# Performance work log

Hardware: AMD Instinct MI355X
Metric: run time of the kernel (lower is better)

## Reference

```python
"""Hybrid decoder layer: parallel head groups (Hymba-style) combining a causal
Conformer convolution module and causal differential attention with ALiBi,
each branch gated Mamba-style by a SiLU path, with sandwich RMSNorm.

Inputs:  x (BATCH, SEQ, D_MODEL) float32, plus per-layer parameters stacked on a
leading DEPTH axis.
Output:  (BATCH, SEQ, D_MODEL) float32.
"""
import math
import jax, jax.numpy as jnp
from jax import lax
import numpy as np

D_MODEL = 1024
BATCH = 8
SEQ = 4096
DEPTH = 1

MIX_WIDTH = D_MODEL
CONV_WIDTH = MIX_WIDTH // 2
CONV_KERNEL = 31
DIFF_WIDTH = MIX_WIDTH - CONV_WIDTH
DIFF_HEADS = 4
DIFF_VDIM = DIFF_WIDTH // DIFF_HEADS
DIFF_QKDIM = DIFF_VDIM // 2
Q_BLOCK = 128
RMS_EPS = 1e-6
LN_EPS = 1e-5
COL_GLU = 2 * CONV_WIDTH
COL_CGATE = CONV_WIDTH
COL_Q = DIFF_WIDTH
COL_K = DIFF_WIDTH
COL_V = DIFF_WIDTH
COL_DGATE = DIFF_WIDTH
IN_COLS = COL_GLU + COL_CGATE + COL_Q + COL_K + COL_V + COL_DGATE


def rmsnorm(x, g, eps=RMS_EPS):
    xf = x.astype(jnp.float32)
    y = xf * lax.rsqrt(jnp.mean(xf * xf, axis=-1, keepdims=True) + eps)
    return (y * g.astype(jnp.float32)).astype(x.dtype)


def layernorm(x, g, b, eps=LN_EPS):
    xf = x.astype(jnp.float32)
    mu = jnp.mean(xf, axis=-1, keepdims=True)
    var = jnp.mean(jnp.square(xf - mu), axis=-1, keepdims=True)
    y = (xf - mu) * lax.rsqrt(var + eps)
    return (y * g.astype(jnp.float32) + b.astype(jnp.float32)).astype(x.dtype)


def lambda_init_for(layer_idx):
    return 0.8 - 0.6 * math.exp(-0.3 * layer_idx)


def alibi_slopes(n_heads):
    return jnp.exp2(-8.0 * (jnp.arange(n_heads, dtype=jnp.float32) + 1.0) / n_heads)


def conformer_conv_branch(u, dw_w, dw_b, ln_g, ln_b, pw_w, pw_b):
    a, b = jnp.split(u, 2, axis=-1)
    h = a * jax.nn.sigmoid(b)
    c = h.shape[-1]
    rhs = dw_w[:, None, :]
    h = lax.conv_general_dilated(
        h, rhs.astype(h.dtype), window_strides=(1,),
        padding=[(CONV_KERNEL - 1, 0)],
        dimension_numbers=("NWC", "WIO", "NWC"),
        feature_group_count=c) + dw_b
    h = layernorm(h, ln_g, ln_b)
    h = jax.nn.silu(h)
    return jnp.einsum("bsc,ce->bse", h, pw_w) + pw_b


def diff_attention(q, k, v, lam, slopes):
    B, S, H = q.shape[0], q.shape[1], q.shape[2]
    nblk = S // Q_BLOCK
    scale = DIFF_QKDIM ** -0.5
    qb = q.reshape(B, nblk, Q_BLOCK, H, 2, DIFF_QKDIM).transpose(1, 0, 2, 3, 4, 5)
    kpos = jnp.arange(S)

    def one_block(args):
        qi, blk = args
        qpos = blk * Q_BLOCK + jnp.arange(Q_BLOCK)
        dist = (qpos[:, None] - kpos[None, :]).astype(jnp.float32)
        bias = jnp.where(dist[None] >= 0, -slopes[:, None, None] * dist[None], -jnp.inf)
        s = jnp.einsum("bqhcd,bkhcd->bhcqk", qi, k).astype(jnp.float32) * scale
        p = jax.nn.softmax(s + bias[None, :, None], axis=-1)
        a = p[:, :, 0] - lam * p[:, :, 1]
        return jnp.einsum("bhqk,bkhe->bqhe", a.astype(v.dtype), v)

    out = lax.map(one_block, (qb, jnp.arange(nblk)))
    return out.transpose(1, 0, 2, 3, 4).reshape(B, S, H, DIFF_VDIM)


def setup_inputs(seed: int = 0) -> dict:
    key = jax.random.key(seed)
    ks = jax.random.split(key, 20)
    f32 = jnp.float32
    L = DEPTH
    nrm = lambda k, shape, s: (jax.random.normal(k, shape, f32) * s)
    return {
        "x": jax.random.normal(ks[0], (BATCH, SEQ, D_MODEL), f32),
        "pre_norm_g": 1.0 + nrm(ks[1], (L, D_MODEL), 0.02),
        "w_in": nrm(ks[2], (L, D_MODEL, IN_COLS), D_MODEL ** -0.5),
        "conv_dw_w": nrm(ks[3], (L, CONV_KERNEL, CONV_WIDTH), CONV_KERNEL ** -0.5),
        "conv_dw_b": nrm(ks[4], (L, CONV_WIDTH), 0.02),
        "conv_ln_g": 1.0 + nrm(ks[5], (L, CONV_WIDTH), 0.02),
        "conv_ln_b": nrm(ks[6], (L, CONV_WIDTH), 0.02),
        "conv_pw_w": nrm(ks[7], (L, CONV_WIDTH, CONV_WIDTH), CONV_WIDTH ** -0.5),
        "conv_pw_b": nrm(ks[8], (L, CONV_WIDTH), 0.02),
        "lambda_q1": nrm(ks[9], (L, DIFF_QKDIM), 0.1),
        "lambda_k1": nrm(ks[10], (L, DIFF_QKDIM), 0.1),
        "lambda_q2": nrm(ks[11], (L, DIFF_QKDIM), 0.1),
        "lambda_k2": nrm(ks[12], (L, DIFF_QKDIM), 0.1),
        "diff_subln_g": 1.0 + nrm(ks[13], (L, DIFF_VDIM), 0.02),
        "w_out": nrm(ks[14], (L, MIX_WIDTH, D_MODEL), MIX_WIDTH ** -0.5),
        "post_norm_g": 1.0 + nrm(ks[15], (L, D_MODEL), 0.02),
    }


def reference(x, pre_norm_g, w_in, conv_dw_w, conv_dw_b, conv_ln_g, conv_ln_b,
              conv_pw_w, conv_pw_b, lambda_q1, lambda_k1, lambda_q2, lambda_k2,
              diff_subln_g, w_out, post_norm_g):
    B, S, _ = x.shape
    slopes = alibi_slopes(DIFF_HEADS)
    split_at = np.cumsum([COL_GLU, COL_CGATE, COL_Q, COL_K, COL_V])
    h = x
    for i in range(DEPTH):
        lam_init = lambda_init_for(i)
        xn = rmsnorm(h, pre_norm_g[i])
        z = jnp.einsum("bsd,dc->bsc", xn, w_in[i])
        u_glu, g_conv, q, k, v, g_diff = jnp.split(z, split_at, axis=-1)

        y_conv = conformer_conv_branch(u_glu, conv_dw_w[i], conv_dw_b[i], conv_ln_g[i],
                                       conv_ln_b[i], conv_pw_w[i], conv_pw_b[i])
        y_conv = y_conv * jax.nn.silu(g_conv)

        qh = q.reshape(B, S, DIFF_HEADS, 2, DIFF_QKDIM)
        kh = k.reshape(B, S, DIFF_HEADS, 2, DIFF_QKDIM)
        vh = v.reshape(B, S, DIFF_HEADS, DIFF_VDIM)
        lq1 = lambda_q1[i].astype(jnp.float32); lk1 = lambda_k1[i].astype(jnp.float32)
        lq2 = lambda_q2[i].astype(jnp.float32); lk2 = lambda_k2[i].astype(jnp.float32)
        lam = jnp.exp(jnp.sum(lq1 * lk1)) - jnp.exp(jnp.sum(lq2 * lk2)) + lam_init
        o = diff_attention(qh, kh, vh, lam, slopes)
        o = rmsnorm(o, diff_subln_g[i]) * (1.0 - lam_init)
        y_diff = o.reshape(B, S, DIFF_WIDTH) * jax.nn.silu(g_diff)

        y = jnp.concatenate([y_conv, y_diff], axis=-1)
        y = jnp.einsum("bsc,cd->bsd", y, w_out[i])
        h = h + rmsnorm(y, post_norm_g[i])
    return h
```

## Files before the change

kernel.hip:

```cpp
#include <hip/hip_runtime.h>
#include <hip/hip_cooperative_groups.h>
#include <cstdio>
#include <cstdint>
namespace cg = cooperative_groups;
__device__ __forceinline__ int lane_id_asm() { int l; asm volatile("v_mbcnt_lo_u32_b32 %0, -1, 0\n\tv_mbcnt_hi_u32_b32 %0, -1, %0" : "=v"(l)); return l; }
namespace pg8 {
#define PG8_LAS __attribute__((address_space(3)))
typedef unsigned short bf16_t;
typedef short bf16x8 __attribute__((ext_vector_type(8)));
typedef float f32x4 __attribute__((ext_vector_type(4)));
typedef unsigned u32x4 __attribute__((ext_vector_type(4)));
constexpr int BM = 256, BK = 64, HALF = 128, HTB = HALF * BK * 2  , STAGE_BYTES = 8 * HTB, NXCD = 8, WGM = 8;

__host__ __device__ __forceinline__ int lds_byte(int r, int c) { const int st = (r >> 4) * 2 + (c >> 5), rr = r & 15, cc = c & 31, ob = rr * 64 + cc * 2; return st * 1024 + (ob ^ (((ob >> 9) & 1) << 5)); }
__host__ __device__ __forceinline__ void stage_rc(int b, int& R, int& C) { const int st = b / 1024, sb = b % 1024, swz = sb ^ (((sb >> 9) & 1) << 5); R = (st >> 1) * 16 + swz / 64; C = (st & 1) * 32 + (swz % 64) / 2; }
__host__ __device__ __forceinline__ int perm32(int rho) { const int n = rho >> 4, i = rho & 15; return 8 * (i >> 2) + 4 * n + (i & 3); }

struct Unit { int pm, pn; };
struct Gemm { const bf16_t* A; const bf16_t* Bt; int M, N, K; };

struct StaticOrder {
    int nM, nN, nwg, G, c;
    __host__ __device__ void init(int M, int N, int G_, int c_) { nM = M / BM; nN = N / BM; nwg = nM * nN; G = G_; c = c_; }
    __host__ __device__ bool next(int i, Unit& u) const {
// ... 551 lines not shown
    GAPB(o[1]=__builtin_amdgcn_mfma_f32_32x32x16_bf16(PAFI(PI,3),VFR(5),o[1],0,0,0), (void)0, C1,sb,10, PO##3,1); \
    GAPB(o[2]=__builtin_amdgcn_mfma_f32_32x32x16_bf16(PAFI(PI,3),VFR(6),o[2],0,0,0), (void)0, C1,sb,12, PO##3,2); \
    GAPB(o[3]=__builtin_amdgcn_mfma_f32_32x32x16_bf16(PAFI(PI,3),VFR(7),o[3],0,0,0), (void)0, C1,sb,14, PO##3,3); \
    l_reg+=sa+c32*sb; \
    }while(0)
  int t=1;
  #undef CMASK
  #define CMASK(P0,P1,t) do{}while(0)
  for(;t+5<NT;t+=2){
    STEP2(pwA,pwB,t,true,true,true);     WAIT_BAR(3); ROT();
    STEP2(pwB,pwA,t+1,true,true,true);   WAIT_BAR(3); ROT();
  }
  #undef CMASK
  #define CMASK(P0,P1,t) do{int jb_=(t)-(NT-4); if(jb_>=0)cmask(P0,P1,jb_,qrel,hi);}while(0)
  #define ENDW(tt) do{ if((tt)+3<NT){WAIT_BAR(3);} else if((tt)+2<NT){WAIT_BAR(2);} else {WAIT_BAR(0);} }while(0)
  for(;t+1<NT;t+=2){
    STEP2(pwA,pwB,t,(t+3<NT),(t+1<NT),(t+1<NT));       ENDW(t);   ROT();
    STEP2(pwB,pwA,t+1,(t+4<NT),(t+2<NT),(t+2<NT));     ENDW(t+1); ROT();
  }
  STEP2(pwA,pwB,NT-1,false,false,false);
  { const int vb=(int)(unsigned)(unsigned long)(vp0+2*sl_cur);
    #pragma unroll
    for(int d0=0;d0<4;++d0){s16x4 lo[4],hh[4];
      #pragma unroll
      for(int ks=0;ks<4;++ks){
        asm volatile("ds_read_b64_tr_b16 %0,%1 offset:%c2":"=&v"(lo[ks]):"v"(vb),"i"(d0*4096+ks*1024):"memory");
        asm volatile("ds_read_b64_tr_b16 %0,%1 offset:%c2":"=&v"(hh[ks]):"v"(vb),"i"(d0*4096+ks*1024+512):"memory");}
      asm volatile("s_waitcnt lgkmcnt(0)":::"memory");SBAR();
      #define PK(k) (bf16x8){lo[k][0],lo[k][1],lo[k][2],lo[k][3],hh[k][0],hh[k][1],hh[k][2],hh[k][3]}
      o[d0]=__builtin_amdgcn_mfma_f32_32x32x16_bf16(PAFI(pwB,0),PK(0),o[d0],0,0,0);
      o[d0]=__builtin_amdgcn_mfma_f32_32x32x16_bf16(PAFI(pwB,1),PK(1),o[d0],0,0,0);
      o[d0]=__builtin_amdgcn_mfma_f32_32x32x16_bf16(PAFI(pwB,2),PK(2),o[d0],0,0,0);
      o[d0]=__builtin_amdgcn_mfma_f32_32x32x16_bf16(PAFI(pwB,3),PK(3),o[d0],0,0,0);
      #undef PK
    } }
  {auto rr=__builtin_amdgcn_permlane32_swap(__float_as_uint(l_reg),__float_as_uint(l_reg),false,false);l_reg=__uint_as_float(rr[0])+__uint_as_float(rr[1]);}
  if(hi==0)wsf[32+r32]=l_reg;
  asm volatile("s_waitcnt lgkmcnt(0)\n\ts_barrier":::"memory");
  float rli[16];
  #pragma unroll
  for(int r=0;r<16;++r)rli[r]=__builtin_amdgcn_rcpf(wsf[32+crow(r,hi)]);
  bf16*Ow=Oh+(rowbase+q0+wid*QBLK)*OP;
  { bf16*stg=(bf16*)(shm)+wid*4096;
    #pragma unroll
    for(int r=0;r<16;++r){const int orow=crow(r,hi);
      #pragma unroll
      for(int d0=0;d0<4;++d0)stg[orow*128+d0*32+r32]=__float2bfloat16(o[d0][r]*rli[r]);}
    asm volatile("s_waitcnt lgkmcnt(0)":::"memory");
    #pragma unroll
    for(int i=0;i<8;++i){const int row=i*4+(lane>>4),ch=lane&15; const u32x4 v=*(const u32x4*)(stg+row*128+ch*8); ATTN_STORE16(Ow+(long)row*OP+ch*8,v);} }
  asm volatile("s_waitcnt lgkmcnt(0)\n\ts_barrier":::"memory");
  #undef DMA_K
  #undef DMA_V
  #undef DMA_V0
  #undef DMA_V1
  #undef CMASK
  #undef ROT
  #undef PKW
  #undef EX
  #undef PIN
  #undef PAFI
  #undef VFR
  #undef VRD
  #undef KSL
  #undef GAPQ
  #undef GAPN
  #undef GAPB
  #undef STEP2
  #undef ENDW
}
#undef SBAR
#undef WAIT_BAR
}

constexpr int NWAVES = 8;
constexpr int M = 32768, DMODEL = 1024, NIN = 3584, SEQL = 4096;
constexpr size_t MiB = 1u << 20;
constexpr size_t WS_ROWSS = 0;
constexpr size_t WS_WIN = 2 * MiB, WS_WO = 10 * MiB, WS_PW = 12 * MiB;
constexpr size_t WS_XN = 16 * MiB, WS_O = WS_XN;
constexpr size_t WS_HG = 80 * MiB, WS_CG = 112 * MiB, WS_Q = 144 * MiB, WS_K = 176 * MiB, WS_V = 208 * MiB, WS_DG = 240 * MiB, WS_U = 272 * MiB;
constexpr size_t WS_Y = 304 * MiB, WS_Y2 = 368 * MiB, WS_END = 432 * MiB;
constexpr int RING_BYTES = 131072, LDS_BYTES = 147456, LDSCTL_OFF = RING_BYTES;
constexpr size_t WS_BAR = 512 * 1024, WS_BAR_BYTES = 16384;
constexpr int NMAX_WORD = 3600, QCTR_WORD = 3712;
#define GAS __attribute__((address_space(1)))
#define LAS __attribute__((address_space(3)))
typedef unsigned short bf16;
typedef unsigned v4u __attribute__((ext_vector_type(4)));
typedef unsigned v2u __attribute__((ext_vector_type(2)));
typedef float f32x4 __attribute__((ext_vector_type(4)));
typedef float f32x2 __attribute__((ext_vector_type(2)));
#define LDS_WAIT() asm volatile("s_waitcnt lgkmcnt(0)" ::: "memory")
__device__ __forceinline__ unsigned pk2(float lo, float hi) { return pg8::cvt_pk_bf16(lo, hi); }
__device__ __forceinline__ float wave_sum(float v) {
#pragma unroll
    for (int o = 1; o < 64; o <<= 1) v += __shfl_xor(v, o);
    return v;
}
__device__ __forceinline__ void p0_transpose_item(const float* W, int K, int N, bf16* WT, int k0, int n0, int dst_row0, LAS float* scr, int lane) {
#pragma unroll
    for (int i = 0; i < 32; ++i) { const int kk = 2 * i + (lane >> 5); scr[kk * 33 + (lane & 31)] = W[(size_t)(k0 + kk) * N + n0 + (lane & 31)]; }
    LDS_WAIT(); asm volatile("" ::: "memory");
    const int c = lane & 7;
#pragma unroll
    for (int j = 0; j < 4; ++j) { const int n = (lane >> 3) + 8 * j; const LAS float* p = scr + (8 * c) * 33 + n;
        v4u o; o.x = pk2(p[0 * 33], p[1 * 33]); o.y = pk2(p[2 * 33], p[3 * 33]); o.z = pk2(p[4 * 33], p[5 * 33]); o.w = pk2(p[6 * 33], p[7 * 33]);
        *(v4u*)(WT + (size_t)(dst_row0 + n) * K + k0 + 8 * c) = o; }
    LDS_WAIT(); asm volatile("" ::: "memory");
}
__device__ __forceinline__ int win_dst_row(int n0) {
    if (n0 >= 1024) return n0;
    if (n0 < 512) return 256 * (n0 >> 7) + (n0 & 127);
    const int n1 = n0 - 512; return 256 * (n1 >> 7) + 128 + (n1 & 127);
}

#define RLX_AGENT __ATOMIC_RELAXED, __HIP_MEMORY_SCOPE_AGENT
#define XB_TMO      128
#define XB_XCNT(j)  (256  + 64 * (j))
#define XB_XSUB(j)  (1280 + 64 * (j))
#define XB_XGEN(j)  (2304 + 64 * (j))
#define XB_TOP      3328
#define XB_TOPGEN   3392
#define XCD_BAR_WORDS 3456
#define XB_SPIN_CAP (1u << 18)

__device__ __forceinline__ unsigned xb_ld(unsigned* p)              { return __hip_atomic_load(p, __ATOMIC_RELAXED, __HIP_MEMORY_SCOPE_AGENT); }
__device__ __forceinline__ unsigned xb_add(unsigned* p, unsigned v) { return __hip_atomic_fetch_add(p, v, __ATOMIC_RELAXED, __HIP_MEMORY_SCOPE_AGENT); }
__device__ __forceinline__ unsigned xb_xcc_id() { return (unsigned)__builtin_amdgcn_s_getreg((3 << 11) | 20) & 0xFu; }
#define XB_SPIN(cond, bar) do { unsigned _sp = 0; while (cond) { __builtin_amdgcn_s_sleep(1); \
    if ((++_sp & 255u) == 0u) { if (xb_ld(&(bar)[XB_TMO])) break; if (_sp > XB_SPIN_CAP) { atomicAdd(&(bar)[XB_TMO], 1u); break; } } } } while (0)

struct XcdBarrier {
    unsigned* bar; unsigned x;
    volatile LAS unsigned* st;
};

__device__ __forceinline__ XcdBarrier xcd_barrier_post(unsigned* bar, volatile LAS unsigned* st) {
    XcdBarrier b; b.bar = bar; b.x = xb_xcc_id(); b.st = st;
    if (threadIdx.x == 0) (void)xb_add(&bar[XB_XCNT(b.x)], 1u);
    return b;
}
__device__ __forceinline__ void xcd_barrier_complete(unsigned* bar, unsigned x, unsigned& nloc, unsigned& nx) {
    const unsigned G = gridDim.x * gridDim.y * gridDim.z;
    unsigned sum, cnt, mine, sp = 0u;
    for (;;) {
        sum = 0u; cnt = 0u; mine = 0u;
#pragma unroll
        for (unsigned j = 0; j < 16; ++j) { const unsigned c = xb_ld(&bar[XB_XCNT(j)]); sum += c; cnt += (c > 0u) ? 1u : 0u; mine = (j == x) ? c : mine; }
        if (sum == G) break;
        __builtin_amdgcn_s_sleep(1);
        if ((++sp & 255u) == 0u) { if (xb_ld(&bar[XB_TMO])) break; if (sp > XB_SPIN_CAP) { atomicAdd(&bar[XB_TMO], 1u); break; } }
    }
    nloc = mine > 0u ? mine : 1u; nx = cnt > 0u ? cnt : 1u;
}

__device__ __forceinline__ void xcd_barrier(const XcdBarrier& b) {
    asm volatile("s_waitcnt vmcnt(0)" ::: "memory");
    __syncthreads();
    if (threadIdx.x == 0) {
        unsigned* bar = b.bar;
        __builtin_amdgcn_s_waitcnt(0);
        unsigned nloc = b.st[0], nx = b.st[1];
        if (nloc == 0u) { xcd_barrier_complete(bar, b.x, nloc, nx); b.st[0] = nloc; b.st[1] = nx; }
        const unsigned old = xb_add(&bar[XB_XSUB(b.x)], 1u);
        const unsigned gen = old / nloc;
        if (old + 1u == (gen + 1u) * nloc) {
            __builtin_amdgcn_fence(__ATOMIC_RELEASE, "agent");
            asm volatile("s_waitcnt vmcnt(0)" ::: "memory");
            const unsigned og = xb_add(&bar[XB_TOP], 1u);
            const unsigned tg = og / nx;
            if (og + 1u == (tg + 1u) * nx) xb_add(&bar[XB_TOPGEN], 1u);
            else XB_SPIN(xb_ld(&bar[XB_TOPGEN]) == tg, bar);
            __builtin_amdgcn_fence(__ATOMIC_ACQUIRE, "agent");
            xb_add(&bar[XB_XGEN(b.x)], 1u);
            asm volatile("s_waitcnt vmcnt(0)" ::: "memory");
        } else {
            XB_SPIN(xb_ld(&bar[XB_XGEN(b.x)]) == gen, bar);
            __builtin_amdgcn_fence(__ATOMIC_ACQUIRE, "agent");
            asm volatile("s_waitcnt vmcnt(0)" ::: "memory");
        }
    }
    __syncthreads();
}

constexpr int CONV_IN_BYTES = 62 * 1024;
__device__ __forceinline__ void conv_phase(LAS unsigned char* lds, int u0, int ustride, int nunits, const bf16* Hg, const float* dw_w, const float* dw_b, const float* ln_g, const float* ln_b, bf16* U, int tid, int lane, int wave) {
    const int cp = tid & 255, tg = tid >> 8;
    f32x2 w[31];
#pragma unroll
    for (int j = 0; j < 31; ++j) w[j] = *(const f32x2*)(dw_w + j * 512 + 2 * cp);
    const f32x2 bias = *(const f32x2*)(dw_b + 2 * cp);
    f32x4 gg[2], bb[2];
#pragma unroll
    for (int j = 0; j < 2; ++j) { gg[j] = *((const f32x4*)ln_g + lane + 64 * j); bb[j] = *((const f32x4*)ln_b + lane + 64 * j); }
    v4u pre[8];
#define CONV_PREFETCH(unit) do { const int row0_ = (unit) * 32, t0_ = row0_ & (SEQL - 1); _Pragma("unroll") for (int k = 0; k < 8; ++k) { const int i = tid + 512 * k, r = i >> 6, ch = i & 63; pre[k] = (v4u){0u, 0u, 0u, 0u}; \
        if (i < 62 * 64 && t0_ - 30 + r >= 0) pre[k] = *(const v4u*)(Hg + (size_t)(row0_ - 30 + r) * 512 + ch * 8); } } while (0)
    if (u0 < nunits) CONV_PREFETCH(u0);
    for (int unit = u0; unit < nunits; unit += ustride) {
        const int row0 = unit * 32;
#pragma unroll
        for (int k = 0; k < 8; ++k) { const int i = tid + 512 * k, r = i >> 6, ch = i & 63; if (i < 62 * 64) *(LAS v4u*)(lds + r * 1024 + ch * 16) = pre[k]; }
        __syncthreads();
        if (unit + ustride < nunits) CONV_PREFETCH(unit + ustride);
#pragma unroll 1
        for (int g = 0; g < 2; ++g) {
            const int tl0 = tg * 16 + g * 8;
            f32x2 acc[8];
#pragma unroll
            for (int o = 0; o < 8; ++o) acc[o] = bias;
#pragma unroll
            for (int i = 0; i < 38; ++i) { const unsigned wv = *(const LAS unsigned*)(lds + (tl0 + i) * 1024 + cp * 4); const f32x2 x = {pg8::bf_lo(wv), pg8::bf_hi(wv)};
#pragma unroll
                for (int o = 0; o < 8; ++o) { const int j = i - o; if (j >= 0 && j <= 30) acc[o] += w[j] * x; } }
#pragma unroll
            for (int o = 0; o < 8; ++o) *(LAS f32x2*)(lds + CONV_IN_BYTES + (tl0 + o) * 2048 + cp * 8) = acc[o];
        }
        __syncthreads();
        f32x4 v[4][2]; float s1[4], s2[4];
#pragma unroll
        for (int k = 0; k < 4; ++k) { const int tl = wave * 4 + k; s1[k] = 0.f;
#pragma unroll
            for (int j = 0; j < 2; ++j) { v[k][j] = *(const LAS f32x4*)(lds + CONV_IN_BYTES + tl * 2048 + (lane + 64 * j) * 16); s1[k] += (v[k][j].x + v[k][j].y) + (v[k][j].z + v[k][j].w); } }
#pragma unroll
        for (int o = 1; o < 64; o <<= 1) {
#pragma unroll
            for (int k = 0; k < 4; ++k) s1[k] += __shfl_xor(s1[k], o); }
#pragma unroll
        for (int k = 0; k < 4; ++k) { const float mean = s1[k] * (1.f / 512.f); s2[k] = 0.f;
#pragma unroll
            for (int j = 0; j < 2; ++j) { v[k][j] = v[k][j] - mean; s2[k] += (v[k][j].x * v[k][j].x + v[k][j].y * v[k][j].y) + (v[k][j].z * v[k][j].z + v[k][j].w * v[k][j].w); } }
#pragma unroll
        for (int o = 1; o < 64; o <<= 1) {
#pragma unroll
            for (int k = 0; k < 4; ++k) s2[k] += __shfl_xor(s2[k], o); }
#pragma unroll
        for (int k = 0; k < 4; ++k) { const int tl = wave * 4 + k; const float rstd = 1.f / sqrtf(s2[k] * (1.f / 512.f) + 1e-5f);
#pragma unroll
            for (int j = 0; j < 2; ++j) { f32x4 y = v[k][j] * rstd * gg[j] + bb[j];
                y.x = pg8::silu_f(y.x); y.y = pg8::silu_f(y.y); y.z = pg8::silu_f(y.z); y.w = pg8::silu_f(y.w);
                v2u o; o.x = pk2(y.x, y.y); o.y = pk2(y.z, y.w); *(v2u*)(U + (size_t)(row0 + tl) * 512 + (lane + 64 * j) * 4) = o; } }
        __syncthreads();
    }
#undef CONV_PREFETCH
}

__device__ __forceinline__ void conv_phase_dyn(LAS unsigned char* lds, int cur, unsigned* qctr, int qbase  , int nunits, const bf16* Hg, const float* dw_w, const float* dw_b, const float* ln_g, const float* ln_b, bf16* U, int tid, int lane, int wave) {
    const int cp = tid & 255, tg = tid >> 8;
    f32x2 w[31];
#pragma unroll
    for (int j = 0; j < 31; ++j) w[j] = *(const f32x2*)(dw_w + j * 512 + 2 * cp);
    const f32x2 bias = *(const f32x2*)(dw_b + 2 * cp);
    f32x4 gg[2], bb[2];
#pragma unroll
    for (int j = 0; j < 2; ++j) { gg[j] = *((const f32x4*)ln_g + lane + 64 * j); bb[j] = *((const f32x4*)ln_b + lane + 64 * j); }
    v4u pre[8];
#define CONV_PREFETCH(unit) do { const int row0_ = (unit) * 32, t0_ = row0_ & (SEQL - 1); _Pragma("unroll") for (int k = 0; k < 8; ++k) { const int i = tid + 512 * k, r = i >> 6, ch = i & 63; pre[k] = (v4u){0u, 0u, 0u, 0u}; \
        if (i < 62 * 64 && t0_ - 30 + r >= 0) pre[k] = *(const v4u*)(Hg + (size_t)(row0_ - 30 + r) * 512 + ch * 8); } } while (0)
    const bool popper = (wave == 0 && lane == 0); volatile LAS unsigned* slot = (volatile LAS unsigned*)(lds + LDSCTL_OFF + 224);
    if (popper) slot[0] = __hip_atomic_fetch_add(qctr, 1u, __ATOMIC_RELAXED, __HIP_MEMORY_SCOPE_AGENT);
    __syncthreads();
    int nxt = qbase + (int)__builtin_amdgcn_readfirstlane(slot[0]);
    if (cur < nunits) CONV_PREFETCH(cur);
    while (cur < nunits) {
        const int unit = cur; const int row0 = unit * 32;
#pragma unroll
        for (int k = 0; k < 8; ++k) { const int i = tid + 512 * k, r = i >> 6, ch = i & 63; if (i < 62 * 64) *(LAS v4u*)(lds + r * 1024 + ch * 16) = pre[k]; }
        __syncthreads();
        unsigned pv = 0u; if (popper) pv = __hip_atomic_fetch_add(qctr, 1u, __ATOMIC_RELAXED, __HIP_MEMORY_SCOPE_AGENT);
        if (nxt < nunits) CONV_PREFETCH(nxt);
#pragma unroll 1
        for (int g = 0; g < 2; ++g) {
            const int tl0 = tg * 16 + g * 8;
            f32x2 acc[8];
#pragma unroll
            for (int o = 0; o < 8; ++o) acc[o] = bias;
#pragma unroll
            for (int i = 0; i < 38; ++i) { const unsigned wv = *(const LAS unsigned*)(lds + (tl0 + i) * 1024 + cp * 4); const f32x2 x = {pg8::bf_lo(wv), pg8::bf_hi(wv)};
#pragma unroll
                for (int o = 0; o < 8; ++o) { const int j = i - o; if (j >= 0 && j <= 30) acc[o] += w[j] * x; } }
#pragma unroll
            for (int o = 0; o < 8; ++o) *(LAS f32x2*)(lds + CONV_IN_BYTES + (tl0 + o) * 2048 + cp * 8) = acc[o];
        }
        __syncthreads();
        f32x4 v[4][2]; float s1[4], s2[4];
#pragma unroll
        for (int k = 0; k < 4; ++k) { const int tl = wave * 4 + k; s1[k] = 0.f;
#pragma unroll
            for (int j = 0; j < 2; ++j) { v[k][j] = *(const LAS f32x4*)(lds + CONV_IN_BYTES + tl * 2048 + (lane + 64 * j) * 16); s1[k] += (v[k][j].x + v[k][j].y) + (v[k][j].z + v[k][j].w); } }
#pragma unroll
        for (int o = 1; o < 64; o <<= 1) {
#pragma unroll
            for (int k = 0; k < 4; ++k) s1[k] += __shfl_xor(s1[k], o); }
#pragma unroll
        for (int k = 0; k < 4; ++k) { const float mean = s1[k] * (1.f / 512.f); s2[k] = 0.f;
#pragma unroll
            for (int j = 0; j < 2; ++j) { v[k][j] = v[k][j] - mean; s2[k] += (v[k][j].x * v[k][j].x + v[k][j].y * v[k][j].y) + (v[k][j].z * v[k][j].z + v[k][j].w * v[k][j].w); } }
#pragma unroll
        for (int o = 1; o < 64; o <<= 1) {
#pragma unroll
            for (int k = 0; k < 4; ++k) s2[k] += __shfl_xor(s2[k], o); }
#pragma unroll
        for (int k = 0; k < 4; ++k) { const int tl = wave * 4 + k; const float rstd = 1.f / sqrtf(s2[k] * (1.f / 512.f) + 1e-5f);
#pragma unroll
            for (int j = 0; j < 2; ++j) { f32x4 y = v[k][j] * rstd * gg[j] + bb[j];
                y.x = pg8::silu_f(y.x); y.y = pg8::silu_f(y.y); y.z = pg8::silu_f(y.z); y.w = pg8::silu_f(y.w);
                v2u o; o.x = pk2(y.x, y.y); o.y = pk2(y.z, y.w); *(v2u*)(U + (size_t)(row0 + tl) * 512 + (lane + 64 * j) * 4) = o; } }
        if (popper) slot[0] = pv;
        __syncthreads();
        cur = nxt; nxt = qbase + (int)__builtin_amdgcn_readfirstlane(slot[0]);
        __syncthreads();
    }
#undef CONV_PREFETCH
}

struct Args { const float* in[16]; float* out; unsigned char* ws; };
__global__ void __launch_bounds__(NWAVES * 64, 2) fwd_megakernel(Args args) {
    extern __shared__ __attribute__((aligned(16))) unsigned char lds[];
    cg::grid_group grid = cg::this_grid();
    LAS unsigned char* L = (LAS unsigned char*)lds;
    const int wave = __builtin_amdgcn_readfirstlane(threadIdx.x >> 6);
#define FRESH_TID() const int lane = lane_id_asm(); const int tid = wave * 64 + lane; (void)tid
    const int G = gridDim.x; const int bx = blockIdx.x; const int vcu = (G % 8 == 0) ? (bx % 8) * (G / 8) + bx / 8 : bx;
    const int gw = vcu * NWAVES + wave, NGW = G * NWAVES;
#define CA4 __attribute__((address_space(4)))
#define PHASE_PTRS() \
    const CA4 Args* A_; { auto kp_ = __builtin_amdgcn_kernarg_segment_ptr(); asm volatile("" : "+s"(kp_)); A_ = (const CA4 Args*)kp_; } \
    unsigned char* ws = A_->ws; (void)ws; \
    const float* x = A_->in[0]; const float* pre_g = A_->in[1]; const float* w_in = A_->in[2]; const float* dw_w = A_->in[3]; const float* dw_b = A_->in[4]; \
    const float* cln_g = A_->in[5]; const float* cln_b = A_->in[6]; const float* pw_w = A_->in[7]; const float* pw_b = A_->in[8]; \
    const float* lq1 = A_->in[9]; const float* lk1 = A_->in[10]; const float* lq2 = A_->in[11]; const float* lk2 = A_->in[12]; \
    const float* sub_g = A_->in[13]; const float* w_out = A_->in[14]; const float* post_g = A_->in[15]; float* out = A_->out; \
    float* rowss = (float*)(ws + WS_ROWSS); \
    bf16 *WinT = (bf16*)(ws + WS_WIN), *WoT = (bf16*)(ws + WS_WO), *PwT = (bf16*)(ws + WS_PW), *XN = (bf16*)(ws + WS_XN), *OB = (bf16*)(ws + WS_O); \
    bf16 *HG = (bf16*)(ws + WS_HG), *CGB = (bf16*)(ws + WS_CG), *QB_ = (bf16*)(ws + WS_Q), *KB = (bf16*)(ws + WS_K), *VB = (bf16*)(ws + WS_V), *DGB = (bf16*)(ws + WS_DG), *UB = (bf16*)(ws + WS_U); \
    bf16 *YB = (bf16*)(ws + WS_Y), *Y2 = (bf16*)(ws + WS_Y2); \
    (void)x; (void)pre_g; (void)w_in; (void)dw_w; (void)dw_b; (void)cln_g; (void)cln_b; (void)pw_w; (void)pw_b; (void)lq1; (void)lk1; (void)lq2; (void)lk2; (void)sub_g; (void)w_out; (void)post_g; (void)out; \
    (void)rowss; (void)WinT; (void)WoT; (void)PwT; (void)XN; (void)OB; (void)HG; (void)CGB; (void)QB_; (void)KB; (void)VB; (void)DGB; (void)UB; (void)YB; (void)Y2
    if (threadIdx.x < 128) ((LAS unsigned*)(L + LDSCTL_OFF))[threadIdx.x] = 0u;
    __syncthreads();
    XcdBarrier bar = xcd_barrier_post((unsigned*)(args.ws + WS_BAR), (volatile LAS unsigned*)(L + LDSCTL_OFF));
    if (args.ws == nullptr) grid.sync();

    {
        PHASE_PTRS(); FRESH_TID();
        LAS float* scr = (LAS float*)(L + wave * 16384);
        constexpr int I_IN = (DMODEL / 64) * (NIN / 32), I_O = (1024 / 64) * (1024 / 32), I_PW = (512 / 64) * (512 / 32);
        for (int it = gw; it < I_IN + I_O + I_PW; it += NGW) {
            int r = it;
            if (r < I_IN) { const int nblk = NIN / 32, kb = r / nblk, nb = r % nblk; p0_transpose_item(w_in, DMODEL, NIN, WinT, 64 * kb, 32 * nb, win_dst_row(32 * nb), scr, lane); continue; } r -= I_IN;
            if (r < I_O) { const int nblk = 1024 / 32, kb = r / nblk, nb = r % nblk; p0_transpose_item(w_out, 1024, 1024, WoT, 64 * kb, 32 * nb, 32 * nb, scr, lane); continue; } r -= I_O;
            { const int nblk = 512 / 32, kb = r / nblk, nb = r % nblk; p0_transpose_item(pw_w, 512, 512, PwT, 64 * kb, 32 * nb, 32 * nb, scr, lane); }
        }
        for (int i = bx * 512 + tid; i < M; i += G * 512) rowss[i] = 0.f;
        f32x4 gv[4];
#pragma unroll
        for (int j = 0; j < 4; ++j) gv[j] = *((const f32x4*)pre_g + lane + 64 * j);
        for (int m0 = gw; m0 < M; m0 += 4 * NGW) {
            f32x4 v[4][4]; float ss[4];
#pragma unroll
            for (int k = 0; k < 4; ++k) { const int m = m0 + k * NGW; const f32x4* xr = (const f32x4*)(x + (size_t)(m < M ? m : m0) * DMODEL) + lane;
#pragma unroll
                for (int j = 0; j < 4; ++j) v[k][j] = __builtin_nontemporal_load(xr + 64 * j); }
#pragma unroll
            for (int k = 0; k < 4; ++k) { ss[k] = 0.f;
#pragma unroll
                for (int j = 0; j < 4; ++j) ss[k] += (v[k][j].x * v[k][j].x + v[k][j].y * v[k][j].y) + (v[k][j].z * v[k][j].z + v[k][j].w * v[k][j].w); }
#pragma unroll
            for (int o = 1; o < 64; o <<= 1) {
#pragma unroll
                for (int k = 0; k < 4; ++k) ss[k] += __shfl_xor(ss[k], o); }
#pragma unroll
            for (int k = 0; k < 4; ++k) { const int m = m0 + k * NGW; if (m < M) { const float rstd = 1.f / sqrtf(ss[k] * (1.f / DMODEL) + 1e-6f);
                v2u* o8 = (v2u*)(XN + (size_t)m * DMODEL) + lane;
#pragma unroll
                for (int j = 0; j < 4; ++j) { const f32x4 y = v[k][j] * rstd * gv[j]; v2u o; o.x = pk2(y.x, y.y); o.y = pk2(y.z, y.w); o8[64 * j] = o; } } }
        }
    }
    xcd_barrier(bar);

    {
        PHASE_PTRS();
        pg8::Gemm g{XN, WinT, M, NIN, DMODEL}; pg8::StaticOrder S; S.init(M, NIN, G, bx);
        pg8::EpiIn E{HG, CGB, QB_, KB, VB, DGB, (unsigned*)(ws + WS_BAR) + NMAX_WORD};
        pg8::gemm_phase<pg8::EpiIn, pg8::StaticOrder, PG8_ALIGN, PG8_SP2>(L, g, S, E, wave);
    }
    xcd_barrier(bar);

    {
        PHASE_PTRS(); FRESH_TID();
        unsigned* ctlw = (unsigned*)(ws + WS_BAR);
        int Wt[8];
#pragma unroll
        for (int i = 0; i < 8; ++i) { const float qm = __uint_as_float(__hip_atomic_load(ctlw + NMAX_WORD + i, RLX_AGENT)), km = __uint_as_float(__hip_atomic_load(ctlw + NMAX_WORD + 8 + i, RLX_AGENT));
            const float Sb = 2.02f * sqrtf(qm * km);
            const float w = (2.f * Sb + 42.f) / (64.f * pg8::alibi_sl(i >> 1)); Wt[i] = w < 64.f ? (int)w + 1 : 64; }
        const unsigned qslot = LDSCTL_OFF + 64;
        float sbmax = 0.f;
#pragma unroll
        for (int i = 0; i < 8; ++i) { const float qm = __uint_as_float(__hip_atomic_load(ctlw + NMAX_WORD + i, RLX_AGENT)), km = __uint_as_float(__hip_atomic_load(ctlw + NMAX_WORD + 8 + i, RLX_AGENT)); sbmax = fmaxf(sbmax, 2.02f * sqrtf(qm * km)); }
        if (sbmax <= 60.f) {
            int u = vcu;
            while (u < 1024) {
                int qb, b, h, c;
                if (u < 512) { qb = 15 - (u >> 5); const int r = u & 31; b = r >> 2; h = 2 + ((r >> 1) & 1); c = r & 1; }
                else { const int v = (u - 512) & 255; h = (u < 768) ? 1 : 0; qb = 15 - (v >> 4); const int r = v & 15; b = r >> 1; c = r & 1; }
                const int hc = 2 * h + c; int W = Wt[0];
#pragma unroll
                for (int i = 1; i < 8; ++i) W = (hc == i) ? Wt[i] : W;
                int T0 = 4 * qb - W; T0 = T0 > 0 ? (T0 & ~1) : 0;
                attn_body::attn_unit2(b, qb, (const attn_body::bf16*)(QB_ + h * 128 + c * 64), (const attn_body::bf16*)(KB + h * 128 + c * 64), (const attn_body::bf16*)(VB + h * 128),
                                      (attn_body::bf16*)(OB + h * 256 + c * 128), pg8::alibi_sl(h), pg8::alibi_c32(h), (char*)lds, wave, T0, ctlw + QCTR_WORD, qslot);
                u = G + (int)__builtin_amdgcn_readfirstlane(*(volatile LAS unsigned*)(L + qslot));
            }
            { const int ucur_ = u - 1024; PHASE_PTRS(); FRESH_TID();
              conv_phase_dyn(L, ucur_, (unsigned*)(ws + WS_BAR) + QCTR_WORD, G - 1024, M / 32, HG, dw_w, dw_b, cln_g, cln_b, UB, tid, lane, wave); }
        } else {
        conv_phase(L, vcu, G, M / 32, HG, dw_w, dw_b, cln_g, cln_b, UB, tid, lane, wave);
        int u = vcu;
        while (u < 2048) {
            const int qb = 15 - (u >> 7), r = u & 127, b = r >> 4, h = (r >> 2) & 3, c = (r >> 1) & 1, vh = r & 1;
            const int hc = 2 * h + c; int W = Wt[0];
#pragma unroll
            for (int i = 1; i < 8; ++i) W = (hc == i) ? Wt[i] : W;
            int T0 = 4 * qb - W; T0 = T0 > 0 ? (T0 & ~1) : 0;
            attn_body::attn_unit<8>(b, qb, (const attn_body::bf16*)(QB_ + h * 128 + c * 64), (const attn_body::bf16*)(KB + h * 128 + c * 64), (const attn_body::bf16*)(VB + h * 128 + vh * 64),
                                    (attn_body::bf16*)(OB + h * 256 + c * 128 + vh * 64), pg8::alibi_sl(h), pg8::alibi_c32(h), (char*)lds, wave, T0, ctlw + QCTR_WORD, qslot);
            u = G + (int)__builtin_amdgcn_readfirstlane(*(volatile LAS unsigned*)(L + qslot));
        }
        }
    }
    xcd_barrier(bar);

    {
        PHASE_PTRS();
        {
            pg8::Gemm g{UB, PwT, M, 512, 512}; pg8::StaticOrder S; S.init(M, 512, G, bx);
            pg8::EpiPw E{CGB, pw_b, YB};
            pg8::gemm_phase<pg8::EpiPw, pg8::StaticOrder, PG8_ALIGN, PG8_SP2>(L, g, S, E, wave);
        }
        FRESH_TID();
        const float lam = expf(wave_sum(lq1[lane] * lk1[lane])) - expf(wave_sum(lq2[lane] * lk2[lane])) + 0.2f;
        const int h = lane >> 4, ec = (lane & 15) * 8;
        float gs[8];
#pragma unroll
        for (int j = 0; j < 8; ++j) gs[j] = sub_g[ec + j] * 0.8f;
        for (int m0 = gw; m0 < M; m0 += 4 * NGW) {
            v4u a[4], bq[4], gt[4];
#pragma unroll
            for (int k = 0; k < 4; ++k) { const int mm = m0 + k * NGW; const size_t m = (size_t)(mm < M ? mm : m0);
                a[k] = *(const v4u*)(OB + m * 1024 + h * 256 + ec); bq[k] = *(const v4u*)(OB + m * 1024 + h * 256 + 128 + ec); gt[k] = *(const v4u*)(DGB + m * 512 + h * 128 + ec); }
#pragma unroll
            for (int k = 0; k < 4; ++k) { const int mm = m0 + k * NGW; if (mm >= M) continue;
                const unsigned aw[4] = {a[k].x, a[k].y, a[k].z, a[k].w}, bw[4] = {bq[k].x, bq[k].y, bq[k].z, bq[k].w}, gw4[4] = {gt[k].x, gt[k].y, gt[k].z, gt[k].w};
                float o[8]; float ss = 0.f;
#pragma unroll
                for (int j = 0; j < 4; ++j) { o[2 * j] = pg8::bf_lo(aw[j]) - lam * pg8::bf_lo(bw[j]); o[2 * j + 1] = pg8::bf_hi(aw[j]) - lam * pg8::bf_hi(bw[j]); ss += o[2 * j] * o[2 * j] + o[2 * j + 1] * o[2 * j + 1]; }
                ss += __shfl_xor(ss, 1); ss += __shfl_xor(ss, 2); ss += __shfl_xor(ss, 4); ss += __shfl_xor(ss, 8);
                const float rstd = 1.f / sqrtf(ss * (1.f / 128.f) + 1e-6f);
                unsigned wv[4];
#pragma unroll
                for (int j = 0; j < 4; ++j) wv[j] = pk2(o[2 * j] * rstd * gs[2 * j] * pg8::bf_lo(gw4[j]), o[2 * j + 1] * rstd * gs[2 * j + 1] * pg8::bf_hi(gw4[j]));
                v4u w; w.x = wv[0]; w.y = wv[1]; w.z = wv[2]; w.w = wv[3];
                *(v4u*)(YB + (size_t)mm * 1024 + 512 + h * 128 + ec) = w; }
        }
    }
    xcd_barrier(bar);

    {
        PHASE_PTRS();
        pg8::Gemm g{YB, WoT, M, 1024, 1024}; pg8::StaticOrder S; S.init(M, 1024, G, bx);
        pg8::EpiOut E{Y2, rowss};
        pg8::gemm_phase<pg8::EpiOut, pg8::StaticOrder, PG8_ALIGN, PG8_SP2>(L, g, S, E, wave);
    }
    xcd_barrier(bar);

    {
        PHASE_PTRS(); FRESH_TID();
        f32x4 gv[4];
#pragma unroll
        for (int j = 0; j < 4; ++j) gv[j] = *((const f32x4*)post_g + lane + 64 * j);
        for (int m0 = gw; m0 < M; m0 += 4 * NGW) {
            f32x4 xv[4][4]; v2u yv[4][4]; float rs[4];
#pragma unroll
            for (int k = 0; k < 4; ++k) { const int mm = m0 + k * NGW; const size_t m = (size_t)(mm < M ? mm : m0); rs[k] = rowss[m];
                const f32x4* xr = (const f32x4*)(x + m * DMODEL) + lane; const v2u* yr = (const v2u*)(Y2 + m * 1024) + lane;
#pragma unroll
                for (int j = 0; j < 4; ++j) { xv[k][j] = __builtin_nontemporal_load(xr + 64 * j); yv[k][j] = yr[64 * j]; } }
#pragma unroll
            for (int k = 0; k < 4; ++k) { const int mm = m0 + k * NGW; if (mm >= M) continue;
                const float rstd = 1.f / sqrtf(rs[k] * (1.f / 1024.f) + 1e-6f); f32x4* orow = (f32x4*)(out + (size_t)mm * DMODEL) + lane;
#pragma unroll
                for (int j = 0; j < 4; ++j) { f32x4 o;
                    o.x = xv[k][j].x + pg8::bf_lo(yv[k][j].x) * rstd * gv[j].x; o.y = xv[k][j].y + pg8::bf_hi(yv[k][j].x) * rstd * gv[j].y; o.z = xv[k][j].z + pg8::bf_lo(yv[k][j].y) * rstd * gv[j].z; o.w = xv[k][j].w + pg8::bf_hi(yv[k][j].y) * rstd * gv[j].w;
                    __builtin_nontemporal_store(o, orow + 64 * j); } }
        }
    }
}

extern "C" void kernel_launch(void* const* d_in, const int* in_sizes, int n_in, void* d_out, int out_size, void* d_ws, size_t ws_size, hipStream_t stream) {
    static int grid = 0;
    if (grid == 0) {
        if (n_in != 16 || out_size != M * DMODEL || ws_size < WS_END) { fprintf(stderr, "kernel_launch: unexpected problem shape (n_in %d, out %d, ws %zu)\n", n_in, out_size, ws_size); grid = -1; return; }
        int dev = 0, cus = 0, per_cu = 0;
        hipGetDevice(&dev); hipDeviceGetAttribute(&cus, hipDeviceAttributeMultiprocessorCount, dev);
        hipFuncSetAttribute((const void*)fwd_megakernel, hipFuncAttributeMaxDynamicSharedMemorySize, LDS_BYTES);
        hipOccupancyMaxActiveBlocksPerMultiprocessor(&per_cu, (const void*)fwd_megakernel, NWAVES * 64, LDS_BYTES);
        if (per_cu < 1) { fprintf(stderr, "kernel_launch: occupancy query reports %d blocks per CU\n", per_cu); per_cu = 1; }
        (void)hipGetLastError();
        grid = cus;
    }
    if (grid < 0) return;
    (void)hipMemsetAsync((char*)d_ws + WS_BAR, 0, WS_BAR_BYTES, stream);
    Args a{};
    for (int i = 0; i < 16; ++i) a.in[i] = (const float*)d_in[i];
    a.out = (float*)d_out; a.ws = (unsigned char*)d_ws;
    void* kargs[] = {&a};
    hipError_t e = hipLaunchCooperativeKernel((const void*)fwd_megakernel, dim3(grid), dim3(NWAVES * 64), kargs, LDS_BYTES, stream);
    if (e != hipSuccess) fprintf(stderr, "cooperative launch failed: %s (grid %d)\n", hipGetErrorString(e), grid);
}
```

Measured before the change: 761.1 us.

## Replace grid-wide barriers with per-XCD group barriers over batch-partitioned work

Result: faster. 713.7 us (-6.2%).

```diff
diff --git a/kernel.hip b/kernel.hip
--- a/kernel.hip
+++ b/kernel.hip
@@ -657,8 +657,8 @@
 constexpr size_t WS_HG = 80 * MiB, WS_CG = 112 * MiB, WS_Q = 144 * MiB, WS_K = 176 * MiB, WS_V = 208 * MiB, WS_DG = 240 * MiB, WS_U = 272 * MiB;
 constexpr size_t WS_Y = 304 * MiB, WS_Y2 = 368 * MiB, WS_END = 432 * MiB;
 constexpr int RING_BYTES = 131072, LDS_BYTES = 147456, LDSCTL_OFF = RING_BYTES;
-constexpr size_t WS_BAR = 512 * 1024, WS_BAR_BYTES = 16384;
-constexpr int NMAX_WORD = 3600, QCTR_WORD = 3712;
+constexpr size_t WS_BAR = 512 * 1024, WS_BAR_BYTES = 24576;
+constexpr int NMAX_WORD = 3600, QCTR_WORD = 3712, GB_WORD = 4096, QG_WORD = 4608, NMG_WORD = 5120;
 #define GAS __attribute__((address_space(1)))
 #define LAS __attribute__((address_space(3)))
 typedef unsigned short bf16;
@@ -759,6 +759,21 @@
     __syncthreads();
 }
 
+__device__ __forceinline__ void group_barrier(unsigned* ctr, unsigned target) {
+    asm volatile("s_waitcnt vmcnt(0)" ::: "memory");
+    __syncthreads();
+    if (threadIdx.x == 0) {
+        __builtin_amdgcn_fence(__ATOMIC_RELEASE, "agent");
+        asm volatile("s_waitcnt vmcnt(0)" ::: "memory");
+        __hip_atomic_fetch_add(ctr, 1u, __ATOMIC_RELAXED, __HIP_MEMORY_SCOPE_AGENT);
+        unsigned sp = 0u;
+        while (__hip_atomic_load(ctr, __ATOMIC_RELAXED, __HIP_MEMORY_SCOPE_AGENT) < target && ++sp < (1u << 22)) __builtin_amdgcn_s_sleep(1);
+        __builtin_amdgcn_fence(__ATOMIC_ACQUIRE, "agent");
+        asm volatile("s_waitcnt vmcnt(0)" ::: "memory");
+    }
+    __syncthreads();
+}
+
 constexpr int CONV_IN_BYTES = 62 * 1024;
 __device__ __forceinline__ void conv_phase(LAS unsigned char* lds, int u0, int ustride, int nunits, const bf16* Hg, const float* dw_w, const float* dw_b, const float* ln_g, const float* ln_b, bf16* U, int tid, int lane, int wave) {
     const int cp = tid & 255, tg = tid >> 8;
@@ -899,6 +914,9 @@
 #define FRESH_TID() const int lane = lane_id_asm(); const int tid = wave * 64 + lane; (void)tid
     const int G = gridDim.x; const int bx = blockIdx.x; const int vcu = (G % 8 == 0) ? (bx % 8) * (G / 8) + bx / 8 : bx;
     const int gw = vcu * NWAVES + wave, NGW = G * NWAVES;
+    const bool grp = (G == 256); const int NGRP = grp ? 8 : 1, GS = G / NGRP, gi = grp ? (bx & 7) : 0, gj = grp ? (bx >> 3) : bx, NB = 8 / NGRP, RPG = M / NGRP;
+    const int gwl = gj * NWAVES + wave, NGWL = GS * NWAVES; unsigned gbt = 0u;
+#define GROUP_BAR() do { gbt += (unsigned)GS; group_barrier((unsigned*)(args.ws + WS_BAR) + GB_WORD + 64 * gi, gbt); } while (0)
 #define CA4 __attribute__((address_space(4)))
 #define PHASE_PTRS() \
     const CA4 Args* A_; { auto kp_ = __builtin_amdgcn_kernarg_segment_ptr(); asm volatile("" : "+s"(kp_)); A_ = (const CA4 Args*)kp_; } \
@@ -958,55 +976,56 @@
     {
         PHASE_PTRS();
         pg8::Gemm g{XN, WinT, M, NIN, DMODEL}; pg8::StaticOrder S; S.init(M, NIN, G, bx);
-        pg8::EpiIn E{HG, CGB, QB_, KB, VB, DGB, (unsigned*)(ws + WS_BAR) + NMAX_WORD};
+        pg8::EpiIn E{HG, CGB, QB_, KB, VB, DGB, (unsigned*)(ws + WS_BAR) + NMG_WORD + 16 * gi};
         pg8::gemm_phase<pg8::EpiIn, pg8::StaticOrder, PG8_ALIGN, PG8_SP2>(L, g, S, E, wave);
     }
-    xcd_barrier(bar);
+    GROUP_BAR();
 
     {
         PHASE_PTRS(); FRESH_TID();
-        unsigned* ctlw = (unsigned*)(ws + WS_BAR);
-        int Wt[8];
-#pragma unroll
-        for (int i = 0; i < 8; ++i) { const float qm = __uint_as_float(__hip_atomic_load(ctlw + NMAX_WORD + i, RLX_AGENT)), km = __uint_as_float(__hip_atomic_load(ctlw + NMAX_WORD + 8 + i, RLX_AGENT));
+        unsigned* ctlw = (unsigned*)(ws + WS_BAR); unsigned* nmx = ctlw + NMG_WORD + 16 * gi; unsigned* qg = ctlw + QG_WORD + 64 * gi;
+        int Wt[8]; float sbmax = 0.f;
+#pragma unroll
+        for (int i = 0; i < 8; ++i) { const float qm = __uint_as_float(__hip_atomic_load(nmx + i, RLX_AGENT)), km = __uint_as_float(__hip_atomic_load(nmx + 8 + i, RLX_AGENT));
             const float Sb = 2.02f * sqrtf(qm * km);
+            sbmax = fmaxf(sbmax, Sb);
             const float w = (2.f * Sb + 42.f) / (64.f * pg8::alibi_sl(i >> 1)); Wt[i] = w < 64.f ? (int)w + 1 : 64; }
         const unsigned qslot = LDSCTL_OFF + 64;
-        float sbmax = 0.f;
-#pragma unroll
-        for (int i = 0; i < 8; ++i) { const float qm = __uint_as_float(__hip_atomic_load(ctlw + NMAX_WORD + i, RLX_AGENT)), km = __uint_as_float(__hip_atomic_load(ctlw + NMAX_WORD + 8 + i, RLX_AGENT)); sbmax = fmaxf(sbmax, 2.02f * sqrtf(qm * km)); }
+        const int NA = 128 * NB, convbase = (RPG / 32) * gi;
         if (sbmax <= 60.f) {
-            int u = vcu;
-            while (u < 1024) {
-                int qb, b, h, c;
-                if (u < 512) { qb = 15 - (u >> 5); const int r = u & 31; b = r >> 2; h = 2 + ((r >> 1) & 1); c = r & 1; }
-                else { const int v = (u - 512) & 255; h = (u < 768) ? 1 : 0; qb = 15 - (v >> 4); const int r = v & 15; b = r >> 1; c = r & 1; }
+            int u = gj;
+            while (u < NA) {
+                const int b = gi * NB + (u >> 7), ul = u & 127; int qb, h, c;
+                if (ul < 44) { qb = 15 - (ul >> 2); h = 2 + ((ul >> 1) & 1); c = ul & 1; }
+                else if (ul < 76) { const int v = ul - 44; h = 1; qb = 15 - (v >> 1); c = v & 1; }
+                else if (ul < 96) { const int v = ul - 76; qb = 4 - (v >> 2); h = 2 + ((v >> 1) & 1); c = v & 1; }
+                else { const int v = ul - 96; h = 0; qb = 15 - (v >> 1); c = v & 1; }
                 const int hc = 2 * h + c; int W = Wt[0];
 #pragma unroll
                 for (int i = 1; i < 8; ++i) W = (hc == i) ? Wt[i] : W;
                 int T0 = 4 * qb - W; T0 = T0 > 0 ? (T0 & ~1) : 0;
                 attn_body::attn_unit2(b, qb, (const attn_body::bf16*)(QB_ + h * 128 + c * 64), (const attn_body::bf16*)(KB + h * 128 + c * 64), (const attn_body::bf16*)(VB + h * 128),
-                                      (attn_body::bf16*)(OB + h * 256 + c * 128), pg8::alibi_sl(h), pg8::alibi_c32(h), (char*)lds, wave, T0, ctlw + QCTR_WORD, qslot);
-                u = G + (int)__builtin_amdgcn_readfirstlane(*(volatile LAS unsigned*)(L + qslot));
+                                      (attn_body::bf16*)(OB + h * 256 + c * 128), pg8::alibi_sl(h), pg8::alibi_c32(h), (char*)lds, wave, T0, qg, qslot);
+                u = GS + (int)__builtin_amdgcn_readfirstlane(*(volatile LAS unsigned*)(L + qslot));
             }
-            { const int ucur_ = u - 1024; PHASE_PTRS(); FRESH_TID();
-              conv_phase_dyn(L, ucur_, (unsigned*)(ws + WS_BAR) + QCTR_WORD, G - 1024, M / 32, HG, dw_w, dw_b, cln_g, cln_b, UB, tid, lane, wave); }
+            { const int ucur_ = convbase + (u - NA), qbase_ = convbase + GS - NA, uend_ = convbase + NA; PHASE_PTRS(); FRESH_TID();
+              conv_phase_dyn(L, ucur_, (unsigned*)(ws + WS_BAR) + QG_WORD + 64 * gi, qbase_, uend_, HG, dw_w, dw_b, cln_g, cln_b, UB, tid, lane, wave); }
         } else {
-        conv_phase(L, vcu, G, M / 32, HG, dw_w, dw_b, cln_g, cln_b, UB, tid, lane, wave);
-        int u = vcu;
-        while (u < 2048) {
-            const int qb = 15 - (u >> 7), r = u & 127, b = r >> 4, h = (r >> 2) & 3, c = (r >> 1) & 1, vh = r & 1;
+        conv_phase(L, convbase + gj, GS, convbase + NA, HG, dw_w, dw_b, cln_g, cln_b, UB, tid, lane, wave);
+        int u = gj;
+        while (u < 2 * NA) {
+            const int b = gi * NB + (u >> 8), r = u & 255, qb = 15 - (r >> 4), h = (r >> 2) & 3, c = (r >> 1) & 1, vh = r & 1;
             const int hc = 2 * h + c; int W = Wt[0];
 #pragma unroll
             for (int i = 1; i < 8; ++i) W = (hc == i) ? Wt[i] : W;
             int T0 = 4 * qb - W; T0 = T0 > 0 ? (T0 & ~1) : 0;
             attn_body::attn_unit<8>(b, qb, (const attn_body::bf16*)(QB_ + h * 128 + c * 64), (const attn_body::bf16*)(KB + h * 128 + c * 64), (const attn_body::bf16*)(VB + h * 128 + vh * 64),
-                                    (attn_body::bf16*)(OB + h * 256 + c * 128 + vh * 64), pg8::alibi_sl(h), pg8::alibi_c32(h), (char*)lds, wave, T0, ctlw + QCTR_WORD, qslot);
-            u = G + (int)__builtin_amdgcn_readfirstlane(*(volatile LAS unsigned*)(L + qslot));
+                                    (attn_body::bf16*)(OB + h * 256 + c * 128 + vh * 64), pg8::alibi_sl(h), pg8::alibi_c32(h), (char*)lds, wave, T0, qg, qslot);
+            u = GS + (int)__builtin_amdgcn_readfirstlane(*(volatile LAS unsigned*)(L + qslot));
         }
         }
     }
-    xcd_barrier(bar);
+    GROUP_BAR();
 
     {
         PHASE_PTRS();
@@ -1021,13 +1040,13 @@
         float gs[8];
 #pragma unroll
         for (int j = 0; j < 8; ++j) gs[j] = sub_g[ec + j] * 0.8f;
-        for (int m0 = gw; m0 < M; m0 += 4 * NGW) {
+        for (int m0 = gwl; m0 < RPG; m0 += 4 * NGWL) {
             v4u a[4], bq[4], gt[4];
 #pragma unroll
-            for (int k = 0; k < 4; ++k) { const int mm = m0 + k * NGW; const size_t m = (size_t)(mm < M ? mm : m0);
+            for (int k = 0; k < 4; ++k) { const int ml = m0 + k * NGWL; const size_t m = (size_t)(RPG * gi + (ml < RPG ? ml : m0));
                 a[k] = *(const v4u*)(OB + m * 1024 + h * 256 + ec); bq[k] = *(const v4u*)(OB + m * 1024 + h * 256 + 128 + ec); gt[k] = *(const v4u*)(DGB + m * 512 + h * 128 + ec); }
 #pragma unroll
-            for (int k = 0; k < 4; ++k) { const int mm = m0 + k * NGW; if (mm >= M) continue;
+            for (int k = 0; k < 4; ++k) { const int ml = m0 + k * NGWL; if (ml >= RPG) continue; const int mm = RPG * gi + ml;
                 const unsigned aw[4] = {a[k].x, a[k].y, a[k].z, a[k].w}, bw[4] = {bq[k].x, bq[k].y, bq[k].z, bq[k].w}, gw4[4] = {gt[k].x, gt[k].y, gt[k].z, gt[k].w};
                 float o[8]; float ss = 0.f;
 #pragma unroll
@@ -1041,7 +1060,7 @@
                 *(v4u*)(YB + (size_t)mm * 1024 + 512 + h * 128 + ec) = w; }
         }
     }
-    xcd_barrier(bar);
+    GROUP_BAR();
 
     {
         PHASE_PTRS();
@@ -1049,22 +1068,22 @@
         pg8::EpiOut E{Y2, rowss};
         pg8::gemm_phase<pg8::EpiOut, pg8::StaticOrder, PG8_ALIGN, PG8_SP2>(L, g, S, E, wave);
     }
-    xcd_barrier(bar);
+    GROUP_BAR();
 
     {
         PHASE_PTRS(); FRESH_TID();
         f32x4 gv[4];
 #pragma unroll
         for (int j = 0; j < 4; ++j) gv[j] = *((const f32x4*)post_g + lane + 64 * j);
-        for (int m0 = gw; m0 < M; m0 += 4 * NGW) {
+        for (int m0 = gwl; m0 < RPG; m0 += 4 * NGWL) {
             f32x4 xv[4][4]; v2u yv[4][4]; float rs[4];
 #pragma unroll
-            for (int k = 0; k < 4; ++k) { const int mm = m0 + k * NGW; const size_t m = (size_t)(mm < M ? mm : m0); rs[k] = rowss[m];
+            for (int k = 0; k < 4; ++k) { const int ml = m0 + k * NGWL; const size_t m = (size_t)(RPG * gi + (ml < RPG ? ml : m0)); rs[k] = rowss[m];
                 const f32x4* xr = (const f32x4*)(x + m * DMODEL) + lane; const v2u* yr = (const v2u*)(Y2 + m * 1024) + lane;
 #pragma unroll
                 for (int j = 0; j < 4; ++j) { xv[k][j] = __builtin_nontemporal_load(xr + 64 * j); yv[k][j] = yr[64 * j]; } }
 #pragma unroll
-            for (int k = 0; k < 4; ++k) { const int mm = m0 + k * NGW; if (mm >= M) continue;
+            for (int k = 0; k < 4; ++k) { const int ml = m0 + k * NGWL; if (ml >= RPG) continue; const int mm = RPG * gi + ml;
                 const float rstd = 1.f / sqrtf(rs[k] * (1.f / 1024.f) + 1e-6f); f32x4* orow = (f32x4*)(out + (size_t)mm * DMODEL) + lane;
 #pragma unroll
                 for (int j = 0; j < 4; ++j) { f32x4 o;
```
